# Performance work log

Hardware: AMD Instinct MI355X
Metric: run time of the kernel (lower is better)

Reference implementation:

```python
"""Hybrid decoder trunk: 4 layers of a macaron block whose token-mixing sub-layer runs
parallel head groups (Hymba-style): differential attention heads (Diff-Transformer) and
multi-scale causal pooling channel groups (PoolFormer-style), sharing one combined input
projection and one output projection.

Input  x: (BATCH, SEQ, D_MODEL) float32
Output   : (BATCH, SEQ, D_MODEL) float32
"""
import math
import jax, jax.numpy as jnp
from jax import lax

D_MODEL = 1024
BATCH = 1
SEQ = 16384
DEPTH = 4

MIX_WIDTH = D_MODEL
ATTN_WIDTH = MIX_WIDTH // 2
POOL_WIDTH = MIX_WIDTH - ATTN_WIDTH
DIFF_HEAD_DIM = 64
N_DIFF_HEADS = ATTN_WIDTH // (2 * DIFF_HEAD_DIM)
N_POOL_GROUPS = 4
POOL_GROUP_WIDTH = POOL_WIDTH // N_POOL_GROUPS
POOL_WINDOWS = (2, 4, 8, 16)
D_FF = ((8 * D_MODEL // 3 + 255) // 256) * 256
IN_WIDTH = 3 * ATTN_WIDTH + POOL_WIDTH
ROPE_THETA = 10000.0
Q_BLOCK = 128
NORM_EPS = 1e-6


def rms_norm(x, g):
    xf = x.astype(jnp.float32)
    y = xf * lax.rsqrt(jnp.mean(xf * xf, axis=-1, keepdims=True) + NORM_EPS)
    return (y * g.astype(jnp.float32)).astype(x.dtype)


def swiglu(h, w_gate, w_up, w_down):
    return (jax.nn.silu(h @ w_gate) * (h @ w_up)) @ w_down


def rope_tables(seq, dim):
    inv_freq = ROPE_THETA ** (-jnp.arange(0, dim, 2, dtype=jnp.float32) / dim)
    ang = jnp.arange(seq, dtype=jnp.float32)[:, None] * inv_freq[None, :]
    ang = jnp.concatenate([ang, ang], axis=-1)
    return jnp.cos(ang), jnp.sin(ang)


def apply_rope(t, cos, sin):
    half = t.shape[-1] // 2
    t1, t2 = t[..., :half], t[..., half:]
    rot = jnp.concatenate([-t2, t1], axis=-1)
    c = cos[None, :, None, None, :]
    s = sin[None, :, None, None, :]
    return (t.astype(jnp.float32) * c + rot.astype(jnp.float32) * s).astype(t.dtype)


def diff_attention(q, k, v, lam):
    """Causal differential attention swept over 128-query blocks.
    q, k: (B, S, H, 2, d) (maps 1 and 2), v: (B, S, H, 2d), lam: scalar.
    Returns (B, S, H, 2d) = (softmax(Q1K1^T) - lam * softmax(Q2K2^T)) V."""
    B, S, H, _, d = q.shape
    nb = S // Q_BLOCK
    scale = d ** -0.5
    kt = jnp.transpose(k, (0, 2, 3, 1, 4))
    vt = jnp.transpose(v, (0, 2, 1, 3))
    qb = (q * scale).reshape(B, nb, Q_BLOCK, H, 2, d).transpose(1, 0, 3, 4, 2, 5)
    key_pos = jnp.arange(S, dtype=jnp.int32)
    starts = jnp.arange(nb, dtype=jnp.int32) * Q_BLOCK

    def block(args):
        q_blk, start = args
        s = jnp.einsum('bhcqd,bhckd->bhcqk', q_blk, kt).astype(jnp.float32)
        q_pos = start + jnp.arange(Q_BLOCK, dtype=jnp.int32)
        mask = key_pos[None, :] <= q_pos[:, None]
        s = jnp.where(mask, s, -jnp.inf)
        p = jax.nn.softmax(s, axis=-1)
        a = p[:, :, 0] - lam * p[:, :, 1]
        return jnp.einsum('bhqk,bhke->bhqe', a.astype(v.dtype), vt)

    out = lax.map(block, (qb, starts))
    return out.transpose(1, 0, 3, 2, 4).reshape(B, S, H, 2 * d)


def pool_mixer(u, w, scale):
    """Multi-scale causal pooling: group g averages over a trailing window POOL_WINDOWS[g]
    (cumulative-sum form, count excludes positions before 0), minus the token itself,
    then a per-group linear map and a per-channel scale. u: (B, S, POOL_WIDTH)."""
    B, S, _ = u.shape
    ug = u.reshape(B, S, N_POOL_GROUPS, POOL_GROUP_WIDTH).astype(jnp.float32)
    cs = jnp.cumsum(ug, axis=1)
    cs = jnp.concatenate([jnp.zeros_like(cs[:, :1]), cs], axis=1)
    pos = jnp.arange(S, dtype=jnp.int32)[:, None]
    win = jnp.array(POOL_WINDOWS, dtype=jnp.int32)[None, :]
    lo = jnp.maximum(pos + 1 - win, 0)
    grp = jnp.arange(N_POOL_GROUPS, dtype=jnp.int32)[None, :]
    window_sum = cs[:, 1:] - cs[:, lo, grp]
    count = jnp.minimum(pos + 1, win).astype(jnp.float32)
    diff = (window_sum / count[None, :, :, None] - ug).astype(u.dtype)
    y = jnp.einsum('bsgc,gce->bsge', diff, w).reshape(B, S, POOL_WIDTH)
    return y * scale


def setup_inputs(seed: int = 0) -> dict:
    key = jax.random.key(seed)
    ks = jax.random.split(key, 24)
    f32 = jnp.float32

    def normal(k, shape, s):
        return jax.random.normal(k, shape, dtype=f32) * s

    def gain(k, shape):
        return 1.0 + normal(k, shape, 0.02)

    return {
        "x": normal(ks[0], (BATCH, SEQ, D_MODEL), 1.0),
        "ffn1_norm": gain(ks[1], (DEPTH, D_MODEL)),
        "ffn1_w_gate": normal(ks[2], (DEPTH, D_MODEL, D_FF), D_MODEL ** -0.5),
        "ffn1_w_up": normal(ks[3], (DEPTH, D_MODEL, D_FF), D_MODEL ** -0.5),
        "ffn1_w_down": normal(ks[4], (DEPTH, D_FF, D_MODEL), D_FF ** -0.5),
        "mix_norm": gain(ks[5], (DEPTH, D_MODEL)),
        "w_in": normal(ks[6], (DEPTH, D_MODEL, IN_WIDTH), D_MODEL ** -0.5),
        "lambda_q1": normal(ks[7], (DEPTH, DIFF_HEAD_DIM), 0.1),
        "lambda_k1": normal(ks[8], (DEPTH, DIFF_HEAD_DIM), 0.1),
        "lambda_q2": normal(ks[9], (DEPTH, DIFF_HEAD_DIM), 0.1),
        "lambda_k2": normal(ks[10], (DEPTH, DIFF_HEAD_DIM), 0.1),
        "subln_gain": gain(ks[11], (DEPTH, 2 * DIFF_HEAD_DIM)),
        "pool_w": normal(ks[12], (DEPTH, N_POOL_GROUPS, POOL_GROUP_WIDTH, POOL_GROUP_WIDTH), POOL_GROUP_WIDTH ** -0.5),
        "pool_scale": gain(ks[13], (DEPTH, POOL_WIDTH)),
        "w_out": normal(ks[14], (DEPTH, MIX_WIDTH, D_MODEL), MIX_WIDTH ** -0.5),
        "ffn2_norm": gain(ks[15], (DEPTH, D_MODEL)),
        "ffn2_w_gate": normal(ks[16], (DEPTH, D_MODEL, D_FF), D_MODEL ** -0.5),
        "ffn2_w_up": normal(ks[17], (DEPTH, D_MODEL, D_FF), D_MODEL ** -0.5),
        "ffn2_w_down": normal(ks[18], (DEPTH, D_FF, D_MODEL), D_FF ** -0.5),
        "final_norm": gain(ks[19], (D_MODEL,)),
    }


def reference(x, ffn1_norm, ffn1_w_gate, ffn1_w_up, ffn1_w_down, mix_norm, w_in,
              lambda_q1, lambda_k1, lambda_q2, lambda_k2, subln_gain, pool_w, pool_scale,
              w_out, ffn2_norm, ffn2_w_gate, ffn2_w_up, ffn2_w_down, final_norm):
    B, S, _ = x.shape
    H, d = N_DIFF_HEADS, DIFF_HEAD_DIM
    cos, sin = rope_tables(S, d)

    for l in range(DEPTH):
        h = rms_norm(x, ffn1_norm[l])
        x = x + 0.5 * swiglu(h, ffn1_w_gate[l], ffn1_w_up[l], ffn1_w_down[l])

        h = rms_norm(x, mix_norm[l])
        proj = h @ w_in[l]
        q = proj[..., :ATTN_WIDTH].reshape(B, S, H, 2, d)
        k = proj[..., ATTN_WIDTH:2 * ATTN_WIDTH].reshape(B, S, H, 2, d)
        v = proj[..., 2 * ATTN_WIDTH:3 * ATTN_WIDTH].reshape(B, S, H, 2 * d)
        u = proj[..., 3 * ATTN_WIDTH:]

        q = apply_rope(q, cos, sin)
        k = apply_rope(k, cos, sin)
        lam_init = 0.8 - 0.6 * math.exp(-0.3 * l)
        lam = (jnp.exp(jnp.sum(lambda_q1[l].astype(jnp.float32) * lambda_k1[l].astype(jnp.float32)))
               - jnp.exp(jnp.sum(lambda_q2[l].astype(jnp.float32) * lambda_k2[l].astype(jnp.float32)))
               + lam_init)
        o = diff_attention(q, k, v, lam)
        o = rms_norm(o, subln_gain[l]) * (1.0 - lam_init)
        o = o.reshape(B, S, ATTN_WIDTH)

        p = pool_mixer(u, pool_w[l], pool_scale[l])

        x = x + jnp.concatenate([o, p], axis=-1) @ w_out[l]

        h = rms_norm(x, ffn2_norm[l])
        x = x + 0.5 * swiglu(h, ffn2_w_gate[l], ffn2_w_up[l], ffn2_w_down[l])

    return rms_norm(x, final_norm)
```

## Files before the change

kernel.hip:

```cpp
#include <hip/hip_runtime.h>
#include <hip/hip_cooperative_groups.h>
#include <cstdio>
#include <cstdint>
namespace cg = cooperative_groups;
namespace pg8 {
#define PG8_LAS __attribute__((address_space(3)))
typedef unsigned short bf16_t;
typedef short bf16x8 __attribute__((ext_vector_type(8)));
typedef float f32x4 __attribute__((ext_vector_type(4)));
typedef unsigned u32x4 __attribute__((ext_vector_type(4)));
constexpr int BM = 256, BK = 64, HALF = 128, HTB = HALF * BK * 2  , STAGE_BYTES = 8 * HTB, NXCD = 8, WGM = 8;

__host__ __device__ __forceinline__ int lds_byte(int r, int c) { const int st = (r >> 4) * 2 + (c >> 5), rr = r & 15, cc = c & 31, ob = rr * 64 + cc * 2; return st * 1024 + (ob ^ (((ob >> 9) & 1) << 5)); }
__host__ __device__ __forceinline__ void stage_rc(int b, int& R, int& C) { const int st = b / 1024, sb = b % 1024, swz = sb ^ (((sb >> 9) & 1) << 5); R = (st >> 1) * 16 + swz / 64; C = (st & 1) * 32 + (swz % 64) / 2; }
__host__ __device__ __forceinline__ int perm32(int rho) { const int n = rho >> 4, i = rho & 15; return 8 * (i >> 2) + 4 * n + (i & 3); }

struct Unit { int pm, pn; };
struct Gemm { const bf16_t* A; const bf16_t* Bt; int M, N, K; };

struct StaticOrder {
    int nM, nN, nwg, G, c;
    __host__ __device__ void init(int M, int N, int G_, int c_) { nM = M / BM; nN = N / BM; nwg = nM * nN; G = G_; c = c_; }
    __host__ __device__ bool next(int i, Unit& u) const {
        const long L = (long)i * G + c; if (L >= nwg) return false;
// ... 163 lines not shown
    for (;;) {
        const bool has_next = S.next(ui + 1, nxt);
        const char* nA = has_next ? (const char*)g.A + (size_t)nxt.pm * tstep : cA; const char* nB = has_next ? (const char*)g.Bt + (size_t)nxt.pn * tstep : cB;
        for (int t = 0; t < nt; t += 2) {
            const bool last = (t == nt - 2);
            const char* a1 = cA + (size_t)(t + 1) * kstep;
            const char* a2 = last ? nA : cA + (size_t)(t + 2) * kstep; const char* b2 = last ? nB : cB + (size_t)(t + 2) * kstep;
            const char* a3 = a2 + kstep; const char* b3 = b2 + kstep;
            if (last && has_next) S.a_ready(nxt);
            if constexpr (SP2) {
            PG8_LDB(B0, 0, 0); PG8_LDB(B1, 0, 1); PG8_SCHED; PG8_LDA(At, 0, 0); PG8_STAGE(PG8_SA(1, 1), a1 + hstep, voffA);
            PG8_WAIT_V(8); PG8_WAIT_L(0); PG8_BAR; PG8_MMA(0, 0, At, B0); PG8_MMA(0, 1, At, B1); PG8_BAR; PG8_SCHED;
            PG8_LDA(At, 0, 1); PG8_STAGE(PG8_SB(0, 0), b2, voffB); PG8_STAGE(PG8_SB(0, 1), b2 + hstep, voffB); PG8_STAGE(PG8_SA(0, 0), a2, voffA);
            PG8_WAIT_V(8); PG8_WAIT_L(0); PG8_BAR; PG8_MMA(1, 0, At, B0); PG8_MMA(1, 1, At, B1); PG8_BAR; PG8_SCHED;
            PG8_LDB(B0, 1, 0); PG8_LDB(B1, 1, 1); PG8_SCHED; PG8_LDA(At, 1, 0); PG8_STAGE(PG8_SA(0, 1), a2 + hstep, voffA);
            PG8_WAIT_V(8); PG8_WAIT_L(0); PG8_BAR; PG8_MMA(0, 0, At, B0); PG8_MMA(0, 1, At, B1); PG8_BAR; PG8_SCHED;
            PG8_LDA(At, 1, 1); PG8_STAGE(PG8_SB(1, 0), b3, voffB); PG8_STAGE(PG8_SB(1, 1), b3 + hstep, voffB); PG8_STAGE(PG8_SA(1, 0), a3, voffA);
            PG8_WAIT_V(8); PG8_WAIT_L(0); PG8_BAR; PG8_MMA(1, 0, At, B0); PG8_MMA(1, 1, At, B1); PG8_BAR; PG8_SCHED;
            } else {
            PG8_LDB(B0, 0, 0); PG8_SCHED; PG8_LDA(At, 0, 0); PG8_STAGE(PG8_SA(1, 1), a1 + hstep, voffA);
            PG8_WAIT_L(8); PG8_BAR; PG8_WAIT_L(0); PG8_MMA(0, 0, At, B0); PG8_BAR; PG8_SCHED;
            PG8_LDB(B1, 0, 1); PG8_STAGE(PG8_SB(0, 0), b2, voffB);
            PG8_BAR; PG8_WAIT_L(0); PG8_MMA(0, 1, At, B1); PG8_BAR;
            PG8_LDA(At, 0, 1); PG8_STAGE(PG8_SA(0, 0), a2, voffA);
            PG8_BAR; PG8_WAIT_L(0); PG8_MMA(1, 0, At, B0); PG8_BAR; PG8_SCHED;
            PG8_STAGE(PG8_SB(0, 1), b2 + hstep, voffB);
            PG8_WAIT_V(6); PG8_BAR; PG8_MMA(1, 1, At, B1); PG8_BAR;
            PG8_LDB(B0, 1, 0); PG8_SCHED; PG8_LDA(At, 1, 0); PG8_STAGE(PG8_SA(0, 1), a2 + hstep, voffA);
            PG8_WAIT_L(8); PG8_BAR; PG8_WAIT_L(0); PG8_MMA(0, 0, At, B0); PG8_BAR; PG8_SCHED;
            PG8_LDB(B1, 1, 1); PG8_STAGE(PG8_SB(1, 0), b3, voffB);
            PG8_BAR; PG8_WAIT_L(0); PG8_MMA(0, 1, At, B1); PG8_BAR;
            PG8_LDA(At, 1, 1); PG8_STAGE(PG8_SA(1, 0), a3, voffA);
            PG8_BAR; PG8_WAIT_L(0); PG8_MMA(1, 0, At, B0); PG8_BAR; PG8_SCHED;
            PG8_STAGE(PG8_SB(1, 1), b3 + hstep, voffB);
            PG8_WAIT_V(6); PG8_BAR; PG8_MMA(1, 1, At, B1); PG8_BAR;
            }
        }
        if constexpr (ALIGN_EPI) { if (wr == 0) PG8_BAR; }
        if constexpr (!Epi::AFTER_DRAIN) { E(acc, cur, wr, wc, fr, fq); S.done(cur); }
        if (!has_next) break;
#pragma unroll
        for (int a = 0; a < 2; ++a)
#pragma unroll
            for (int b = 0; b < 2; ++b)
#pragma unroll
                for (int m = 0; m < 4; ++m)
#pragma unroll
                    for (int n = 0; n < 2; ++n) acc[a][b][m][n] = (f32x4){0.f, 0.f, 0.f, 0.f};
        cur = nxt; cA = nA; cB = nB; ++ui;
        if constexpr (ALIGN_EPI) { if (wr == 1) PG8_BAR; }
    }
    PG8_WAIT_V(0);
    if constexpr (!ALIGN_EPI) { if (wr == 0) PG8_BAR; }
    PG8_BAR;
    if constexpr (Epi::AFTER_DRAIN) { E.fused(acc, cur, wr, wc, fr, fq, lds, wid, lane); S.done(cur); }
#undef PG8_SA
#undef PG8_SB
#undef PG8_STAGE
#undef PG8_LDA
#undef PG8_LDB
#undef PG8_MMA
#undef PG8_WAIT_V
#undef PG8_WAIT_L
#undef PG8_BAR
#undef PG8_SCHED
}
}

#ifndef PG8_SP2
#define PG8_SP2 true
#endif
#ifndef PG8_ALIGN
#define PG8_ALIGN true
#endif
#include <hip/hip_bf16.h>
#include <cmath>
namespace attn_body {
using bf16=__hip_bfloat16;
using bf16x8=__attribute__((ext_vector_type(8)))short;
using s16x4=__attribute__((ext_vector_type(4)))short;
using f32x16=__attribute__((ext_vector_type(16)))float;
using u32x4=__attribute__((ext_vector_type(4)))unsigned;
constexpr int BATCH=1,NHEAD=16,SEQ=16384,D=64,DM=2112,DMO=1024;
constexpr int NW=8,NWA=4,QBLK=32,RB=2,QB=QBLK*RB*NWA,KVBLK=64,NQB=SEQ/QB;
constexpr int ATTN_PITCH=DM, ATTN_UNIT_ROWS=QB;
__device__ __forceinline__ int crow(int r,int hi){return (r&3)+8*(r>>2)+4*hi;}
#define SBAR() __builtin_amdgcn_sched_barrier(0)
__device__ __forceinline__ void cmask(f32x16&p0,f32x16&p1,int jb,int qrel,int hi){
  const float NEG=-INFINITY; int kb=64*jb+4*hi;
  #pragma unroll
  for(int r=0;r<16;++r){int kv=kb+(r&3)+8*(r>>2); if(kv>qrel)p0[r]=NEG; if(kv+32>qrel)p1[r]=NEG;}
}

constexpr int NSLOT=3, SLOTB=8192;
constexpr int NVSLOT=3, VSLOTB=16384;
constexpr int LDS_K=0, LDS_V=NSLOT*SLOTB, LDS_P=LDS_V+NVSLOT*VSLOTB, LDS_WS=LDS_P+2*RB*NWA*4096, WSF_STRIDE=256, LDS_BYTES=LDS_WS+NWA*WSF_STRIDE*4;
constexpr float C2=0.125f*1.4426950408889634f;
__device__ __forceinline__ void glds16(const void*gsrc,unsigned lds_dst){unsigned keep;
  asm volatile("s_mov_b32 %0, m0\n\ts_mov_b32 m0, %2\n\ts_nop 0\n\tglobal_load_lds_dwordx4 %1, off\n\ts_mov_b32 m0, %0":"=&s"(keep):"v"(gsrc),"s"(lds_dst):"memory");}
__device__ __forceinline__ float max3f(float a,float b,float c){float r;asm("v_max3_f32 %0, %1, %2, %3":"=v"(r):"v"(a),"v"(b),"v"(c));return r;}
__device__ __forceinline__ float max2f(float a,float b){float r;asm("v_max_f32_e32 %0, %1, %2":"=v"(r):"v"(a),"v"(b));return r;}
__device__ __forceinline__ float fadd_s(float a,float b){float r;asm("v_add_f32_e32 %0, %1, %2":"=v"(r):"v"(a),"v"(b));return r;}
__device__ __forceinline__ float fsub_s(float a,float b){float r;asm("v_sub_f32_e32 %0, %1, %2":"=v"(r):"v"(a),"v"(b));return r;}
typedef float f32x2_t __attribute__((ext_vector_type(2))); typedef __bf16 bf16x2_t __attribute__((ext_vector_type(2)));
__device__ __forceinline__ unsigned cvtpk_s(float lo,float hi){f32x2_t v={lo,hi};bf16x2_t b=__builtin_convertvector(v,bf16x2_t);return __builtin_bit_cast(unsigned,b);}
#define WAIT_BAR(N) asm volatile("s_waitcnt vmcnt(" #N ") lgkmcnt(0)\n\ts_barrier":::"memory")

__device__ __forceinline__ void qkt(f32x16&p0,f32x16&p1,const char*Kslot,const bf16x8*qr,const f32x16&negm,int r32,int hi){
  const char*kb=Kslot+hi*1024+r32*16;
  #pragma unroll
  for(int d0=0;d0<4;++d0){
    const bf16x8 b0=*reinterpret_cast<const bf16x8*>(kb+d0*2048);
    const bf16x8 b1=*reinterpret_cast<const bf16x8*>(kb+d0*2048+512);
    if(d0==0){p0=__builtin_amdgcn_mfma_f32_32x32x16_bf16(b0,qr[0],negm,0,0,0);p1=__builtin_amdgcn_mfma_f32_32x32x16_bf16(b1,qr[0],negm,0,0,0);}
    else{p0=__builtin_amdgcn_mfma_f32_32x32x16_bf16(b0,qr[d0],p0,0,0,0);p1=__builtin_amdgcn_mfma_f32_32x32x16_bf16(b1,qr[d0],p1,0,0,0);}}
}
typedef __attribute__((address_space(3))) const char* lds_cptr;
typedef short v4i16_t __attribute__((ext_vector_type(4)));
__device__ __forceinline__ void kload8(bf16x8*kf,lds_cptr kp){
  kf[0]=*(const __attribute__((address_space(3))) bf16x8*)(kp);      kf[1]=*(const __attribute__((address_space(3))) bf16x8*)(kp+512);
  kf[2]=*(const __attribute__((address_space(3))) bf16x8*)(kp+2048); kf[3]=*(const __attribute__((address_space(3))) bf16x8*)(kp+2560);
  kf[4]=*(const __attribute__((address_space(3))) bf16x8*)(kp+4096); kf[5]=*(const __attribute__((address_space(3))) bf16x8*)(kp+4608);
  kf[6]=*(const __attribute__((address_space(3))) bf16x8*)(kp+6144); kf[7]=*(const __attribute__((address_space(3))) bf16x8*)(kp+6656);
}
__device__ __forceinline__ void kload2(bf16x8*kf,lds_cptr kp,int j){ kf[2*j]=*(const __attribute__((address_space(3))) bf16x8*)(kp+j*2048); kf[2*j+1]=*(const __attribute__((address_space(3))) bf16x8*)(kp+j*2048+512); }
__device__ __forceinline__ s16x4 vtr(lds_cptr p){ return __builtin_bit_cast(s16x4,__builtin_amdgcn_ds_read_tr16_b64_v4i16((__attribute__((address_space(3))) v4i16_t*)p)); }
__device__ __forceinline__ float rowmax(const f32x16&p0,const f32x16&p1){
  float a=max3f(p0[0],p0[1],p1[0]),b=max3f(p0[2],p0[3],p1[1]);a=max3f(a,p1[2],p1[3]);
  #pragma unroll
  for(int r=4;r<16;r+=4){a=max3f(a,p0[r],p0[r+1]);b=max3f(b,p0[r+2],p0[r+3]);a=max3f(a,p1[r],p1[r+1]);b=max3f(b,p1[r+2],p1[r+3]);}
  const float m=max2f(a,b);
  auto rr=__builtin_amdgcn_permlane32_swap(__float_as_uint(m),__float_as_uint(m),false,false);
  return max2f(__uint_as_float(rr[0]),__uint_as_float(rr[1]));
}
__device__ __forceinline__ void pv(f32x16*o,int vb,bf16x8 pa0,bf16x8 pa1,bf16x8 pa2,bf16x8 pa3){
  #pragma unroll
  for(int d0=0;d0<2;++d0){s16x4 lo[4],hi[4];
    #pragma unroll
    for(int ks=0;ks<4;++ks){
      asm volatile("ds_read_b64_tr_b16 %0,%1 offset:%c2":"=&v"(lo[ks]):"v"(vb),"i"(d0*4096+ks*1024):"memory");
      asm volatile("ds_read_b64_tr_b16 %0,%1 offset:%c2":"=&v"(hi[ks]):"v"(vb),"i"(d0*4096+ks*1024+512):"memory");}
    asm volatile("s_waitcnt lgkmcnt(0)":::"memory");SBAR();
    #define PK(k) (bf16x8){lo[k][0],lo[k][1],lo[k][2],lo[k][3],hi[k][0],hi[k][1],hi[k][2],hi[k][3]}
    o[d0]=__builtin_amdgcn_mfma_f32_32x32x16_bf16(pa0,PK(0),o[d0],0,0,0);
    o[d0]=__builtin_amdgcn_mfma_f32_32x32x16_bf16(pa1,PK(1),o[d0],0,0,0);
    o[d0]=__builtin_amdgcn_mfma_f32_32x32x16_bf16(pa2,PK(2),o[d0],0,0,0);
    o[d0]=__builtin_amdgcn_mfma_f32_32x32x16_bf16(pa3,PK(3),o[d0],0,0,0);
    #undef PK
  }
}

#ifndef ATTN_STORE16
#define ATTN_STORE16(p,v) (*(u32x4*)(p)=(v))
#endif
template<int THRL> __device__ __forceinline__ void attn_unit(int qb,const bf16*Q,const bf16*__restrict__ K,const bf16*__restrict__ V,bf16*O,char*shm){
  int tid_=threadIdx.x; asm volatile("":"+v"(tid_)); const int tid=tid_,lane=tid&63,r32=lane&31,hi=lane>>5; const int wid=__builtin_amdgcn_readfirstlane(tid>>6);
  const int q0=qb*QB; const int wa=wid&3; const bool roleA=wid<NWA;
  const unsigned lds0=(unsigned)(uintptr_t)shm;
  float*wsf=(float*)(shm+LDS_WS)+wa*WSF_STRIDE;
  const bf16*ksrc=K+(long)lane*DM+wid*8;
  const bf16*vsrc=V+(long)(16*(wid&3)+(lane>>2))*DM+(wid>>2)*32+(lane&3)*8;
  const unsigned kdst=lds0+LDS_K+wid*1024, vdst=lds0+LDS_V+wid*1024;
  #define DMA_K(t,s3) glds16(ksrc+(long)(t)*KVBLK*DM,(unsigned)__builtin_amdgcn_readfirstlane(kdst+(s3)*SLOTB))
  #define DMA_V(t,s3) do{ const unsigned vd_=(unsigned)__builtin_amdgcn_readfirstlane(vdst+(s3)*VSLOTB); glds16(vsrc+(long)(t)*KVBLK*DM,vd_); glds16(vsrc+(long)(t)*KVBLK*DM+64,(unsigned)__builtin_amdgcn_readfirstlane(vd_+8192)); }while(0)
  const lds_cptr shm3=(lds_cptr)shm;
  typedef __attribute__((address_space(3))) char* lds_wptr; typedef __attribute__((address_space(3))) u32x4 lds_u32x4;
  const int NT=(q0+QB)/KVBLK;
  DMA_K(0,0);DMA_V(0,0);DMA_K(1,1);
  int c0=0,c1=1,c2=2;
  #define ROT3() do{ const int x_=c0; c0=c1; c1=c2; c2=x_; }while(0)
  #define PKW(P,B) cvtpk_s(P[B],P[B+1])
  #define MX3(a,b,c) __builtin_fmaxf(__builtin_fmaxf((a),(b)),(c))
  if(roleA){
    const bf16*Qw=Q+(long)(q0+wa*(QBLK*RB))*DM;
    bf16x8 qr[RB][4];
    #pragma unroll
    for(int rb=0;rb<RB;++rb)
      #pragma unroll
      for(int d0=0;d0<4;++d0)qr[rb][d0]=*reinterpret_cast<const bf16x8*>(&Qw[(long)(rb*QBLK+r32)*DM+d0*16+hi*8]);
    float mhat[RB],l_reg[RB]; f32x16 negm[RB];
    #pragma unroll
    for(int rb=0;rb<RB;++rb){mhat[rb]=0.f;l_reg[rb]=0.f;negm[rb]=f32x16{};}
    const lds_wptr pwr0=(lds_wptr)shm+LDS_P+wa*(2*RB*4096)+lane*16;
    const lds_cptr kp0=shm3+LDS_K+hi*1024+r32*16;
    WAIT_BAR(3);
    for(int t=0;t<NT;++t){
      if(t+2<NT)DMA_K(t+2,c2); if(t+1<NT)DMA_V(t+1,c1);
      bf16x8 kf[8]; kload8(kf,kp0+c0*SLOTB); SBAR();
      #pragma unroll
      for(int rb=0;rb<RB;++rb){
        f32x16 C0,C1;
        C0=__builtin_amdgcn_mfma_f32_32x32x16_bf16(kf[0],qr[rb][0],negm[rb],0,0,0); C1=__builtin_amdgcn_mfma_f32_32x32x16_bf16(kf[1],qr[rb][0],negm[rb],0,0,0);
        C0=__builtin_amdgcn_mfma_f32_32x32x16_bf16(kf[2],qr[rb][1],C0,0,0,0);       C1=__builtin_amdgcn_mfma_f32_32x32x16_bf16(kf[3],qr[rb][1],C1,0,0,0);
        C0=__builtin_amdgcn_mfma_f32_32x32x16_bf16(kf[4],qr[rb][2],C0,0,0,0);       C1=__builtin_amdgcn_mfma_f32_32x32x16_bf16(kf[5],qr[rb][2],C1,0,0,0);
        C0=__builtin_amdgcn_mfma_f32_32x32x16_bf16(kf[6],qr[rb][3],C0,0,0,0);       C1=__builtin_amdgcn_mfma_f32_32x32x16_bf16(kf[7],qr[rb][3],C1,0,0,0);
        { const int jb_=t-(NT-4); if(jb_>=0)cmask(C0,C1,jb_,wa*(QBLK*RB)+rb*QBLK+r32,hi); }
        float a=MX3(C0[0],C0[1],C1[0]),b=MX3(C0[2],C0[3],C1[1]); a=MX3(a,C1[2],C1[3]);
        #pragma unroll
        for(int r=4;r<16;r+=4){a=MX3(a,C0[r],C0[r+1]);b=MX3(b,C0[r+2],C0[r+3]);a=MX3(a,C1[r],C1[r+1]);b=MX3(b,C1[r+2],C1[r+3]);}
        float rm=__builtin_fmaxf(a,b); { auto rr=__builtin_amdgcn_permlane32_swap(__float_as_uint(rm),__float_as_uint(rm),false,false); rm=__builtin_fmaxf(__uint_as_float(rr[0]),__uint_as_float(rr[1])); }
        bool resc=false;
        if(t==0 || __any(rm>(float)THRL)){
          const float dl=(t==0)?rm:__builtin_fmaxf(rm,0.f); mhat[rb]+=dl;
          #pragma unroll
          for(int r=0;r<16;++r){C0[r]-=dl;C1[r]-=dl;}
          #pragma unroll
          for(int r=0;r<16;++r)negm[rb][r]=-mhat[rb];
          if(t!=0){ const float f=__builtin_amdgcn_exp2f(-dl); l_reg[rb]*=f; if(hi==0)wsf[64+((t&1)*RB+rb)*32+r32]=f; resc=true; } }
        if(lane==0)wsf[192+(t&1)*RB+rb]=resc?1.0f:0.0f;
        #pragma unroll
        for(int r=0;r<16;++r){C0[r]=__builtin_amdgcn_exp2f(C0[r]);C1[r]=__builtin_amdgcn_exp2f(C1[r]);}
        { float s0=C0[0]+C0[1],s1=C1[0]+C1[1];
          #pragma unroll
          for(int r=2;r<16;++r){s0+=C0[r];s1+=C1[r];}
          l_reg[rb]+=s0+s1; }
        { const u32x4 pw0=(u32x4){PKW(C0,0),PKW(C0,2),PKW(C0,4),PKW(C0,6)},pw1=(u32x4){PKW(C0,8),PKW(C0,10),PKW(C0,12),PKW(C0,14)},pw2=(u32x4){PKW(C1,0),PKW(C1,2),PKW(C1,4),PKW(C1,6)},pw3=(u32x4){PKW(C1,8),PKW(C1,10),PKW(C1,12),PKW(C1,14)};
          const lds_wptr pp_=pwr0+((t&1)*RB+rb)*4096; *(lds_u32x4*)(pp_)=pw0; *(lds_u32x4*)(pp_+1024)=pw1; *(lds_u32x4*)(pp_+2048)=pw2; *(lds_u32x4*)(pp_+3072)=pw3; }
        if(t==NT-1){ auto rr=__builtin_amdgcn_permlane32_swap(__float_as_uint(l_reg[rb]),__float_as_uint(l_reg[rb]),false,false); const float lt=__uint_as_float(rr[0])+__uint_as_float(rr[1]); if(hi==0)wsf[rb*32+r32]=lt; }
      }
      if(t+2<NT){WAIT_BAR(3);}else if(t+1<NT){WAIT_BAR(2);}else{WAIT_BAR(0);}
      ROT3();
    }
  } else {
    f32x16 o[RB][4];
    #pragma unroll
    for(int rb=0;rb<RB;++rb){o[rb][0]=f32x16{};o[rb][1]=f32x16{};o[rb][2]=f32x16{};o[rb][3]=f32x16{};}
    const lds_cptr prd0=shm3+LDS_P+wa*(2*RB*4096)+lane*16;
    const lds_cptr vp0=shm3+LDS_V+((lane>>4)&1)*32+(lane&3)*8+(4*hi+((lane&15)>>2))*64;
    #define CONSUME(tt,vs3) do{ const int par_=(tt)&1; \
      _Pragma("unroll") for(int rb=0;rb<RB;++rb){ if(wsf[192+par_*RB+rb]!=0.0f){ _Pragma("unroll") for(int d_=0;d_<4;++d_) _Pragma("unroll") for(int r=0;r<16;++r)o[rb][d_][r]*=wsf[64+(par_*RB+rb)*32+crow(r,hi)]; } } \
      const lds_cptr pp_=prd0+par_*(RB*4096); const lds_cptr vp_=vp0+(vs3)*VSLOTB; \
      _Pragma("unroll") for(int h_=0;h_<2;++h_){ bf16x8 pa_[RB][2]; s16x4 vl_[8],vh_[8]; \
        _Pragma("unroll") for(int k2_=0;k2_<2;++k2_){ const int k_=2*h_+k2_; \
          _Pragma("unroll") for(int rb=0;rb<RB;++rb)pa_[rb][k2_]=*(const __attribute__((address_space(3))) bf16x8*)(pp_+rb*4096+k_*1024); \
          _Pragma("unroll") for(int d_=0;d_<4;++d_){ vl_[d_*2+k2_]=vtr(vp_+(d_*4096+k_*1024)); vh_[d_*2+k2_]=vtr(vp_+(d_*4096+k_*1024+512)); } } \
        SBAR(); \
        _Pragma("unroll") for(int k2_=0;k2_<2;++k2_) _Pragma("unroll") for(int d_=0;d_<4;++d_){ const int i_=d_*2+k2_; const bf16x8 vf_=(bf16x8){vl_[i_][0],vl_[i_][1],vl_[i_][2],vl_[i_][3],vh_[i_][0],vh_[i_][1],vh_[i_][2],vh_[i_][3]}; \
          _Pragma("unroll") for(int rb=0;rb<RB;++rb)o[rb][d_]=__builtin_amdgcn_mfma_f32_32x32x16_bf16(pa_[rb][k2_],vf_,o[rb][d_],0,0,0); } \
        SBAR(); } }while(0)
    WAIT_BAR(3);
    for(int t=0;t<NT;++t){
      if(t+2<NT)DMA_K(t+2,c2); if(t+1<NT)DMA_V(t+1,c1);
      if(t>=1)CONSUME(t-1,c2);
      if(t+2<NT){WAIT_BAR(3);}else if(t+1<NT){WAIT_BAR(2);}else{WAIT_BAR(0);}
      ROT3();
    }
    CONSUME(NT-1,c2);
    bf16*Ow=O+(long)(q0+wa*(QBLK*RB))*DMO;
    { bf16*stg=(bf16*)(shm+LDS_P)+wa*(RB*4096);
      asm volatile("s_waitcnt lgkmcnt(0)":::"memory");
      #pragma unroll
      for(int rb=0;rb<RB;++rb){
        #pragma unroll
        for(int r=0;r<16;++r){const int orow=rb*32+crow(r,hi); const float rl=__builtin_amdgcn_rcpf(wsf[orow]);
          #pragma unroll
          for(int d0=0;d0<4;++d0)stg[orow*128+d0*32+r32]=__float2bfloat16(o[rb][d0][r]*rl);} }
      asm volatile("s_waitcnt lgkmcnt(0)":::"memory");
      #pragma unroll
      for(int i=0;i<16;++i){const int row=i*4+(lane>>4),ch=lane&15; const u32x4 v=*(const u32x4*)(stg+row*128+ch*8); ATTN_STORE16(Ow+(long)row*DMO+ch*8,v);} }
    #undef CONSUME
  }
  asm volatile("s_waitcnt lgkmcnt(0)\n\ts_barrier":::"memory");
  #undef DMA_K
  #undef DMA_V
  #undef ROT3
  #undef PKW
  #undef MX3
}
constexpr int ATTN_LDS_BYTES=LDS_BYTES;
struct AttnTensors { const bf16* Q; const bf16* K; const bf16* V; bf16* O; };
struct AttnUnit { int hc; int qb; };
struct StaticOrder {
  int vcu, G, bx;
  __device__ __forceinline__ StaticOrder(int grid,int block):vcu((grid%8==0)?(block%8)*(grid/8)+block/8:block),G(grid),bx(block){}
  __device__ __forceinline__ bool next(int i,AttnUnit&u)const{
    if(G==256){ if(i>=2)return false; const int s=vcu&31; u.hc=vcu>>5; u.qb=(i==0)?63-s:s; return true; }
    const int idx=i*G+bx; if(idx>=8*NQB)return false; u.hc=idx&7; u.qb=NQB-1-(idx>>3); return true; }
};
template<class Sched,int THRL=8> __device__ __forceinline__ void attn_phase(char*lds,const AttnTensors&T,const Sched&S){
  AttnUnit u;
  for(int i=0;S.next(i,u);++i){ const int h=u.hc>>1,c=u.hc&1;
    attn_unit<THRL>(u.qb,T.Q+h*128+c*64,T.K+h*128+c*64,T.V+h*128,T.O+u.hc*128,lds); }
}
#undef SBAR
#undef WAIT_BAR
}
constexpr int NWAVES = 8;
constexpr int M = 16384, D = 1024, FF = 2816, NGU = 2 * FF, NIN = 2048, DEPTH = 4;
constexpr size_t MiB = 1u << 20;
constexpr size_t WS_ROWSS = 1 * MiB;
constexpr size_t WS_ROPE = 2 * MiB;
constexpr size_t WS_XB = 8 * MiB;
constexpr size_t WS_H = 40 * MiB;
constexpr size_t WS_QKVU = 40 * MiB;
constexpr size_t WS_OBUF = 108 * MiB;
constexpr size_t WS_CAT = 140 * MiB;
constexpr size_t WS_W = 172 * MiB;
constexpr size_t OFF_GU1 = 0, OFF_DN1 = 11 * MiB, OFF_IN = 16 * MiB + 512 * 1024, OFF_OUT = 20 * MiB + 512 * 1024, OFF_GU2 = 22 * MiB + 512 * 1024, OFF_DN2 = 33 * MiB + 512 * 1024, W_LAYER = 39 * MiB;
constexpr size_t WS_END = WS_W + DEPTH * W_LAYER;
static_assert(attn_body::ATTN_LDS_BYTES <= 147392 && (size_t)NGU * D * 2 == 11 * MiB && (size_t)D * FF * 2 == 5 * MiB + 512 * 1024 && WS_H + (size_t)M * FF * 2 <= WS_CAT && WS_ROWSS + 16 * (size_t)M * 4 <= WS_ROPE && WS_ROPE + (size_t)M * 64 * 4 <= WS_XB, "ws map");
constexpr int LDS_BYTES = 147456;

#define LAS __attribute__((address_space(3)))
typedef unsigned short bf16;
typedef unsigned v4u __attribute__((ext_vector_type(4)));
typedef unsigned v2u __attribute__((ext_vector_type(2)));
typedef float f32x4 __attribute__((ext_vector_type(4)));
#define LDS_WAIT() asm volatile("s_waitcnt lgkmcnt(0)" ::: "memory")
__device__ __forceinline__ unsigned f2bf(float f) { unsigned u = __builtin_bit_cast(unsigned, f); return (u + 0x7fffu + ((u >> 16) & 1u)) >> 16; }
__device__ __forceinline__ unsigned pk2(float lo, float hi) { return f2bf(lo) | (f2bf(hi) << 16); }
__device__ __forceinline__ float bflo(unsigned w) { return __builtin_bit_cast(float, w << 16); }
__device__ __forceinline__ float bfhi(unsigned w) { return __builtin_bit_cast(float, w & 0xffff0000u); }
__device__ __forceinline__ float wave_sum(float v) {
#pragma unroll
    for (int o = 1; o < 64; o <<= 1) v += __shfl_xor(v, o);
    return v;
}
__device__ __forceinline__ void tr_item(const float* W, int N, int k0, int n0, const float* gk, bf16* WT, int Kd, int rbase, int rstride, int lane) {
    const int kblk = lane & 7, n4 = lane >> 3;
    const float* src = W + (size_t)(k0 + 8 * kblk) * N + n0 + 4 * n4;
    f32x4 v[8];
#pragma unroll
    for (int i = 0; i < 8; ++i) v[i] = __builtin_nontemporal_load((const f32x4*)(src + (size_t)i * N));
    if (gk) { const f32x4 g0 = *(const f32x4*)(gk + k0 + 8 * kblk), g1 = *(const f32x4*)(gk + k0 + 8 * kblk + 4);
#pragma unroll
        for (int i = 0; i < 4; ++i) { v[i] = v[i] * g0[i]; v[4 + i] = v[4 + i] * g1[i]; } }
#pragma unroll
    for (int e = 0; e < 4; ++e) { v4u o; o.x = pk2(v[0][e], v[1][e]); o.y = pk2(v[2][e], v[3][e]); o.z = pk2(v[4][e], v[5][e]); o.w = pk2(v[6][e], v[7][e]);
        *(v4u*)(WT + (size_t)(rbase + (4 * n4 + e) * rstride) * Kd + k0 + 8 * kblk) = o; }
}

#define XB_TMO      128
#define XB_XCNT(j)  (256  + 64 * (j))
#define XB_XSUB(j)  (1280 + 64 * (j))
#define XB_XGEN(j)  (2304 + 64 * (j))
#define XB_TOP      3328
#define XB_TOPGEN   3392
#define XCD_BAR_WORDS 3456
#define XB_SPIN_CAP (1u << 18)

__device__ __forceinline__ unsigned xb_ld(unsigned* p)              { return __hip_atomic_load(p, __ATOMIC_RELAXED, __HIP_MEMORY_SCOPE_AGENT); }
__device__ __forceinline__ unsigned xb_add(unsigned* p, unsigned v) { return __hip_atomic_fetch_add(p, v, __ATOMIC_RELAXED, __HIP_MEMORY_SCOPE_AGENT); }
__device__ __forceinline__ unsigned xb_xcc_id() { return (unsigned)__builtin_amdgcn_s_getreg((3 << 11) | 20) & 0xFu; }
#define XB_SPIN(cond, bar) do { unsigned _sp = 0; while (cond) { __builtin_amdgcn_s_sleep(1); \
// ... 224 lines not shown
```

Before: 5.405 ms.

## Replace producer/consumer warp split with unified per-warp flash attention

```diff
diff --git a/kernel.hip b/kernel.hip
--- a/kernel.hip
+++ b/kernel.hip
@@ -269,7 +269,7 @@
 using f32x16=__attribute__((ext_vector_type(16)))float;
 using u32x4=__attribute__((ext_vector_type(4)))unsigned;
 constexpr int BATCH=1,NHEAD=16,SEQ=16384,D=64,DM=2112,DMO=1024;
-constexpr int NW=8,NWA=4,QBLK=32,RB=2,QB=QBLK*RB*NWA,KVBLK=64,NQB=SEQ/QB;
+constexpr int NW=8,QBLK=32,QB=QBLK*NW,KVBLK=64,NQB=SEQ/QB;
 constexpr int ATTN_PITCH=DM, ATTN_UNIT_ROWS=QB;
 __device__ __forceinline__ int crow(int r,int hi){return (r&3)+8*(r>>2)+4*hi;}
 #define SBAR() __builtin_amdgcn_sched_barrier(0)
@@ -281,7 +281,7 @@
 
 constexpr int NSLOT=3, SLOTB=8192;
 constexpr int NVSLOT=3, VSLOTB=16384;
-constexpr int LDS_K=0, LDS_V=NSLOT*SLOTB, LDS_P=LDS_V+NVSLOT*VSLOTB, LDS_WS=LDS_P+2*RB*NWA*4096, WSF_STRIDE=256, LDS_BYTES=LDS_WS+NWA*WSF_STRIDE*4;
+constexpr int LDS_K=0, LDS_V=NSLOT*SLOTB, LDS_P=LDS_V+NVSLOT*VSLOTB, LDS_WS=LDS_P+NW*8192, WSF_STRIDE=64, LDS_BYTES=LDS_WS+NW*WSF_STRIDE*4;
 constexpr float C2=0.125f*1.4426950408889634f;
 __device__ __forceinline__ void glds16(const void*gsrc,unsigned lds_dst){unsigned keep;
   asm volatile("s_mov_b32 %0, m0\n\ts_mov_b32 m0, %2\n\ts_nop 0\n\tglobal_load_lds_dwordx4 %1, off\n\ts_mov_b32 m0, %0":"=&s"(keep):"v"(gsrc),"s"(lds_dst):"memory");}
@@ -342,111 +342,98 @@
 #endif
 template<int THRL> __device__ __forceinline__ void attn_unit(int qb,const bf16*Q,const bf16*__restrict__ K,const bf16*__restrict__ V,bf16*O,char*shm){
   int tid_=threadIdx.x; asm volatile("":"+v"(tid_)); const int tid=tid_,lane=tid&63,r32=lane&31,hi=lane>>5; const int wid=__builtin_amdgcn_readfirstlane(tid>>6);
-  const int q0=qb*QB; const int wa=wid&3; const bool roleA=wid<NWA;
+  const int q0=qb*QB;
   const unsigned lds0=(unsigned)(uintptr_t)shm;
-  float*wsf=(float*)(shm+LDS_WS)+wa*WSF_STRIDE;
+  float*wsf=(float*)(shm+LDS_WS)+wid*WSF_STRIDE;
   const bf16*ksrc=K+(long)lane*DM+wid*8;
   const bf16*vsrc=V+(long)(16*(wid&3)+(lane>>2))*DM+(wid>>2)*32+(lane&3)*8;
   const unsigned kdst=lds0+LDS_K+wid*1024, vdst=lds0+LDS_V+wid*1024;
   #define DMA_K(t,s3) glds16(ksrc+(long)(t)*KVBLK*DM,(unsigned)__builtin_amdgcn_readfirstlane(kdst+(s3)*SLOTB))
   #define DMA_V(t,s3) do{ const unsigned vd_=(unsigned)__builtin_amdgcn_readfirstlane(vdst+(s3)*VSLOTB); glds16(vsrc+(long)(t)*KVBLK*DM,vd_); glds16(vsrc+(long)(t)*KVBLK*DM+64,(unsigned)__builtin_amdgcn_readfirstlane(vd_+8192)); }while(0)
   const lds_cptr shm3=(lds_cptr)shm;
-  typedef __attribute__((address_space(3))) char* lds_wptr; typedef __attribute__((address_space(3))) u32x4 lds_u32x4;
   const int NT=(q0+QB)/KVBLK;
-  DMA_K(0,0);DMA_V(0,0);DMA_K(1,1);
+  DMA_K(0,0);DMA_V(0,0);DMA_K(1,1);DMA_V(1,1);
   int c0=0,c1=1,c2=2;
   #define ROT3() do{ const int x_=c0; c0=c1; c1=c2; c2=x_; }while(0)
   #define PKW(P,B) cvtpk_s(P[B],P[B+1])
   #define MX3(a,b,c) __builtin_fmaxf(__builtin_fmaxf((a),(b)),(c))
-  if(roleA){
-    const bf16*Qw=Q+(long)(q0+wa*(QBLK*RB))*DM;
-    bf16x8 qr[RB][4];
+  const bf16*Qw=Q+(long)(q0+wid*QBLK)*DM;
+  bf16x8 qr[4];
+  #pragma unroll
+  for(int d0=0;d0<4;++d0)qr[d0]=*reinterpret_cast<const bf16x8*>(&Qw[(long)r32*DM+d0*16+hi*8]);
+  float mhat=0.f,l_reg=0.f; f32x16 negm=f32x16{};
+  f32x16 o[4]; o[0]=f32x16{};o[1]=f32x16{};o[2]=f32x16{};o[3]=f32x16{};
+  const int qrel=wid*QBLK+r32;
+  const lds_cptr kp0=shm3+LDS_K+hi*1024+r32*16;
+  const lds_cptr vp0=shm3+LDS_V+((lane>>4)&1)*32+(lane&3)*8+(4*hi+((lane&15)>>2))*64;
+  WAIT_BAR(3);
+  for(int t=0;t<NT;++t){
+    if(t+2<NT){DMA_K(t+2,c2);DMA_V(t+2,c2);}
+    f32x16 C0,C1;
+    { bf16x8 kf[8]; kload8(kf,kp0+c0*SLOTB); SBAR();
+      C0=__builtin_amdgcn_mfma_f32_32x32x16_bf16(kf[0],qr[0],negm,0,0,0); C1=__builtin_amdgcn_mfma_f32_32x32x16_bf16(kf[1],qr[0],negm,0,0,0);
+      C0=__builtin_amdgcn_mfma_f32_32x32x16_bf16(kf[2],qr[1],C0,0,0,0);   C1=__builtin_amdgcn_mfma_f32_32x32x16_bf16(kf[3],qr[1],C1,0,0,0);
+      C0=__builtin_amdgcn_mfma_f32_32x32x16_bf16(kf[4],qr[2],C0,0,0,0);   C1=__builtin_amdgcn_mfma_f32_32x32x16_bf16(kf[5],qr[2],C1,0,0,0);
+      C0=__builtin_amdgcn_mfma_f32_32x32x16_bf16(kf[6],qr[3],C0,0,0,0);   C1=__builtin_amdgcn_mfma_f32_32x32x16_bf16(kf[7],qr[3],C1,0,0,0); }
+    const lds_cptr vp_=vp0+c0*VSLOTB; s16x4 vl_[8],vh_[8];
     #pragma unroll
-    for(int rb=0;rb<RB;++rb)
+    for(int k2=0;k2<2;++k2)
       #pragma unroll
-      for(int d0=0;d0<4;++d0)qr[rb][d0]=*reinterpret_cast<const bf16x8*>(&Qw[(long)(rb*QBLK+r32)*DM+d0*16+hi*8]);
-    float mhat[RB],l_reg[RB]; f32x16 negm[RB];
+      for(int d_=0;d_<4;++d_){ vl_[d_*2+k2]=vtr(vp_+(d_*4096+k2*1024)); vh_[d_*2+k2]=vtr(vp_+(d_*4096+k2*1024+512)); }
+    SBAR();
+    { const int jb_=t-(NT-4); if(jb_>=0)cmask(C0,C1,jb_,qrel,hi); }
+    float a=MX3(C0[0],C0[1],C1[0]),b=MX3(C0[2],C0[3],C1[1]); a=MX3(a,C1[2],C1[3]);
     #pragma unroll
-    for(int rb=0;rb<RB;++rb){mhat[rb]=0.f;l_reg[rb]=0.f;negm[rb]=f32x16{};}
-    const lds_wptr pwr0=(lds_wptr)shm+LDS_P+wa*(2*RB*4096)+lane*16;
-    const lds_cptr kp0=shm3+LDS_K+hi*1024+r32*16;
-    WAIT_BAR(3);
-    for(int t=0;t<NT;++t){
-      if(t+2<NT)DMA_K(t+2,c2); if(t+1<NT)DMA_V(t+1,c1);
-      bf16x8 kf[8]; kload8(kf,kp0+c0*SLOTB); SBAR();
+    for(int r=4;r<16;r+=4){a=MX3(a,C0[r],C0[r+1]);b=MX3(b,C0[r+2],C0[r+3]);a=MX3(a,C1[r],C1[r+1]);b=MX3(b,C1[r+2],C1[r+3]);}
+    float rm=__builtin_fmaxf(a,b); { auto rr=__builtin_amdgcn_permlane32_swap(__float_as_uint(rm),__float_as_uint(rm),false,false); rm=__builtin_fmaxf(__uint_as_float(rr[0]),__uint_as_float(rr[1])); }
+    if(t==0 || __any(rm>(float)THRL)){
+      const float dl=(t==0)?rm:__builtin_fmaxf(rm,0.f); mhat+=dl;
       #pragma unroll
-      for(int rb=0;rb<RB;++rb){
-        f32x16 C0,C1;
-        C0=__builtin_amdgcn_mfma_f32_32x32x16_bf16(kf[0],qr[rb][0],negm[rb],0,0,0); C1=__builtin_amdgcn_mfma_f32_32x32x16_bf16(kf[1],qr[rb][0],negm[rb],0,0,0);
-        C0=__builtin_amdgcn_mfma_f32_32x32x16_bf16(kf[2],qr[rb][1],C0,0,0,0);       C1=__builtin_amdgcn_mfma_f32_32x32x16_bf16(kf[3],qr[rb][1],C1,0,0,0);
-        C0=__builtin_amdgcn_mfma_f32_32x32x16_bf16(kf[4],qr[rb][2],C0,0,0,0);       C1=__builtin_amdgcn_mfma_f32_32x32x16_bf16(kf[5],qr[rb][2],C1,0,0,0);
-        C0=__builtin_amdgcn_mfma_f32_32x32x16_bf16(kf[6],qr[rb][3],C0,0,0,0);       C1=__builtin_amdgcn_mfma_f32_32x32x16_bf16(kf[7],qr[rb][3],C1,0,0,0);
-        { const int jb_=t-(NT-4); if(jb_>=0)cmask(C0,C1,jb_,wa*(QBLK*RB)+rb*QBLK+r32,hi); }
-        float a=MX3(C0[0],C0[1],C1[0]),b=MX3(C0[2],C0[3],C1[1]); a=MX3(a,C1[2],C1[3]);
+      for(int r=0;r<16;++r){C0[r]-=dl;C1[r]-=dl;}
+      #pragma unroll
+      for(int r=0;r<16;++r)negm[r]=-mhat;
+      if(t!=0){ const float f=__builtin_amdgcn_exp2f(-dl); l_reg*=f; if(hi==0)wsf[r32]=f; asm volatile("s_waitcnt lgkmcnt(0)":::"memory");
         #pragma unroll
-        for(int r=4;r<16;r+=4){a=MX3(a,C0[r],C0[r+1]);b=MX3(b,C0[r+2],C0[r+3]);a=MX3(a,C1[r],C1[r+1]);b=MX3(b,C1[r+2],C1[r+3]);}
-        float rm=__builtin_fmaxf(a,b); { auto rr=__builtin_amdgcn_permlane32_swap(__float_as_uint(rm),__float_as_uint(rm),false,false); rm=__builtin_fmaxf(__uint_as_float(rr[0]),__uint_as_float(rr[1])); }
-        bool resc=false;
-        if(t==0 || __any(rm>(float)THRL)){
-          const float dl=(t==0)?rm:__builtin_fmaxf(rm,0.f); mhat[rb]+=dl;
+        for(int d_=0;d_<4;++d_)
           #pragma unroll
-          for(int r=0;r<16;++r){C0[r]-=dl;C1[r]-=dl;}
-          #pragma unroll
-          for(int r=0;r<16;++r)negm[rb][r]=-mhat[rb];
-          if(t!=0){ const float f=__builtin_amdgcn_exp2f(-dl); l_reg[rb]*=f; if(hi==0)wsf[64+((t&1)*RB+rb)*32+r32]=f; resc=true; } }
-        if(lane==0)wsf[192+(t&1)*RB+rb]=resc?1.0f:0.0f;
+          for(int r=0;r<16;++r)o[d_][r]*=wsf[crow(r,hi)]; } }
+    #pragma unroll
+    for(int r=0;r<16;++r){C0[r]=__builtin_amdgcn_exp2f(C0[r]);C1[r]=__builtin_amdgcn_exp2f(C1[r]);}
+    { float s0=C0[0]+C0[1],s1=C1[0]+C1[1];
+      #pragma unroll
+      for(int r=2;r<16;++r){s0+=C0[r];s1+=C1[r];}
+      l_reg+=s0+s1; }
+    const u32x4 pw0=(u32x4){PKW(C0,0),PKW(C0,2),PKW(C0,4),PKW(C0,6)},pw1=(u32x4){PKW(C0,8),PKW(C0,10),PKW(C0,12),PKW(C0,14)},pw2=(u32x4){PKW(C1,0),PKW(C1,2),PKW(C1,4),PKW(C1,6)},pw3=(u32x4){PKW(C1,8),PKW(C1,10),PKW(C1,12),PKW(C1,14)};
+    SBAR();
+    #pragma unroll
+    for(int d_=0;d_<4;++d_){ o[d_]=__builtin_amdgcn_mfma_f32_32x32x16_bf16(__builtin_bit_cast(bf16x8,pw0),(bf16x8){vl_[d_*2][0],vl_[d_*2][1],vl_[d_*2][2],vl_[d_*2][3],vh_[d_*2][0],vh_[d_*2][1],vh_[d_*2][2],vh_[d_*2][3]},o[d_],0,0,0); }
+    #pragma unroll
+    for(int d_=0;d_<4;++d_){ o[d_]=__builtin_amdgcn_mfma_f32_32x32x16_bf16(__builtin_bit_cast(bf16x8,pw1),(bf16x8){vl_[d_*2+1][0],vl_[d_*2+1][1],vl_[d_*2+1][2],vl_[d_*2+1][3],vh_[d_*2+1][0],vh_[d_*2+1][1],vh_[d_*2+1][2],vh_[d_*2+1][3]},o[d_],0,0,0); }
+    SBAR();
+    { s16x4 wl_[8],wh_[8];
+      #pragma unroll
+      for(int k2=0;k2<2;++k2)
         #pragma unroll
-        for(int r=0;r<16;++r){C0[r]=__builtin_amdgcn_exp2f(C0[r]);C1[r]=__builtin_amdgcn_exp2f(C1[r]);}
-        { float s0=C0[0]+C0[1],s1=C1[0]+C1[1];
-          #pragma unroll
-          for(int r=2;r<16;++r){s0+=C0[r];s1+=C1[r];}
-          l_reg[rb]+=s0+s1; }
-        { const u32x4 pw0=(u32x4){PKW(C0,0),PKW(C0,2),PKW(C0,4),PKW(C0,6)},pw1=(u32x4){PKW(C0,8),PKW(C0,10),PKW(C0,12),PKW(C0,14)},pw2=(u32x4){PKW(C1,0),PKW(C1,2),PKW(C1,4),PKW(C1,6)},pw3=(u32x4){PKW(C1,8),PKW(C1,10),PKW(C1,12),PKW(C1,14)};
-          const lds_wptr pp_=pwr0+((t&1)*RB+rb)*4096; *(lds_u32x4*)(pp_)=pw0; *(lds_u32x4*)(pp_+1024)=pw1; *(lds_u32x4*)(pp_+2048)=pw2; *(lds_u32x4*)(pp_+3072)=pw3; }
-        if(t==NT-1){ auto rr=__builtin_amdgcn_permlane32_swap(__float_as_uint(l_reg[rb]),__float_as_uint(l_reg[rb]),false,false); const float lt=__uint_as_float(rr[0])+__uint_as_float(rr[1]); if(hi==0)wsf[rb*32+r32]=lt; }
-      }
-      if(t+2<NT){WAIT_BAR(3);}else if(t+1<NT){WAIT_BAR(2);}else{WAIT_BAR(0);}
-      ROT3();
-    }
-  } else {
-    f32x16 o[RB][4];
+        for(int d_=0;d_<4;++d_){ wl_[d_*2+k2]=vtr(vp_+(d_*4096+(2+k2)*1024)); wh_[d_*2+k2]=vtr(vp_+(d_*4096+(2+k2)*1024+512)); }
+      SBAR();
+      #pragma unroll
+      for(int d_=0;d_<4;++d_){ o[d_]=__builtin_amdgcn_mfma_f32_32x32x16_bf16(__builtin_bit_cast(bf16x8,pw2),(bf16x8){wl_[d_*2][0],wl_[d_*2][1],wl_[d_*2][2],wl_[d_*2][3],wh_[d_*2][0],wh_[d_*2][1],wh_[d_*2][2],wh_[d_*2][3]},o[d_],0,0,0); }
+      #pragma unroll
+      for(int d_=0;d_<4;++d_){ o[d_]=__builtin_amdgcn_mfma_f32_32x32x16_bf16(__builtin_bit_cast(bf16x8,pw3),(bf16x8){wl_[d_*2+1][0],wl_[d_*2+1][1],wl_[d_*2+1][2],wl_[d_*2+1][3],wh_[d_*2+1][0],wh_[d_*2+1][1],wh_[d_*2+1][2],wh_[d_*2+1][3]},o[d_],0,0,0); } }
+    if(t+2<NT){WAIT_BAR(3);}else{WAIT_BAR(0);}
+    ROT3();
+  }
+  { auto rr=__builtin_amdgcn_permlane32_swap(__float_as_uint(l_reg),__float_as_uint(l_reg),false,false); l_reg=__uint_as_float(rr[0])+__uint_as_float(rr[1]); }
+  if(hi==0)wsf[32+r32]=l_reg; asm volatile("s_waitcnt lgkmcnt(0)":::"memory");
+  bf16*Ow=O+(long)(q0+wid*QBLK)*DMO;
+  { bf16*stg=(bf16*)(shm+LDS_P)+wid*4096;
     #pragma unroll
-    for(int rb=0;rb<RB;++rb){o[rb][0]=f32x16{};o[rb][1]=f32x16{};o[rb][2]=f32x16{};o[rb][3]=f32x16{};}
-    const lds_cptr prd0=shm3+LDS_P+wa*(2*RB*4096)+lane*16;
-    const lds_cptr vp0=shm3+LDS_V+((lane>>4)&1)*32+(lane&3)*8+(4*hi+((lane&15)>>2))*64;
-    #define CONSUME(tt,vs3) do{ const int par_=(tt)&1; \
-      _Pragma("unroll") for(int rb=0;rb<RB;++rb){ if(wsf[192+par_*RB+rb]!=0.0f){ _Pragma("unroll") for(int d_=0;d_<4;++d_) _Pragma("unroll") for(int r=0;r<16;++r)o[rb][d_][r]*=wsf[64+(par_*RB+rb)*32+crow(r,hi)]; } } \
-      const lds_cptr pp_=prd0+par_*(RB*4096); const lds_cptr vp_=vp0+(vs3)*VSLOTB; \
-      _Pragma("unroll") for(int h_=0;h_<2;++h_){ bf16x8 pa_[RB][2]; s16x4 vl_[8],vh_[8]; \
-        _Pragma("unroll") for(int k2_=0;k2_<2;++k2_){ const int k_=2*h_+k2_; \
-          _Pragma("unroll") for(int rb=0;rb<RB;++rb)pa_[rb][k2_]=*(const __attribute__((address_space(3))) bf16x8*)(pp_+rb*4096+k_*1024); \
-          _Pragma("unroll") for(int d_=0;d_<4;++d_){ vl_[d_*2+k2_]=vtr(vp_+(d_*4096+k_*1024)); vh_[d_*2+k2_]=vtr(vp_+(d_*4096+k_*1024+512)); } } \
-        SBAR(); \
-        _Pragma("unroll") for(int k2_=0;k2_<2;++k2_) _Pragma("unroll") for(int d_=0;d_<4;++d_){ const int i_=d_*2+k2_; const bf16x8 vf_=(bf16x8){vl_[i_][0],vl_[i_][1],vl_[i_][2],vl_[i_][3],vh_[i_][0],vh_[i_][1],vh_[i_][2],vh_[i_][3]}; \
-          _Pragma("unroll") for(int rb=0;rb<RB;++rb)o[rb][d_]=__builtin_amdgcn_mfma_f32_32x32x16_bf16(pa_[rb][k2_],vf_,o[rb][d_],0,0,0); } \
-        SBAR(); } }while(0)
-    WAIT_BAR(3);
-    for(int t=0;t<NT;++t){
-      if(t+2<NT)DMA_K(t+2,c2); if(t+1<NT)DMA_V(t+1,c1);
-      if(t>=1)CONSUME(t-1,c2);
-      if(t+2<NT){WAIT_BAR(3);}else if(t+1<NT){WAIT_BAR(2);}else{WAIT_BAR(0);}
-      ROT3();
-    }
-    CONSUME(NT-1,c2);
-    bf16*Ow=O+(long)(q0+wa*(QBLK*RB))*DMO;
-    { bf16*stg=(bf16*)(shm+LDS_P)+wa*(RB*4096);
-      asm volatile("s_waitcnt lgkmcnt(0)":::"memory");
+    for(int r=0;r<16;++r){const int orow=crow(r,hi); const float rl=__builtin_amdgcn_rcpf(wsf[32+orow]);
       #pragma unroll
-      for(int rb=0;rb<RB;++rb){
-        #pragma unroll
-        for(int r=0;r<16;++r){const int orow=rb*32+crow(r,hi); const float rl=__builtin_amdgcn_rcpf(wsf[orow]);
-          #pragma unroll
-          for(int d0=0;d0<4;++d0)stg[orow*128+d0*32+r32]=__float2bfloat16(o[rb][d0][r]*rl);} }
-      asm volatile("s_waitcnt lgkmcnt(0)":::"memory");
-      #pragma unroll
-      for(int i=0;i<16;++i){const int row=i*4+(lane>>4),ch=lane&15; const u32x4 v=*(const u32x4*)(stg+row*128+ch*8); ATTN_STORE16(Ow+(long)row*DMO+ch*8,v);} }
-    #undef CONSUME
-  }
+      for(int d0=0;d0<4;++d0)stg[orow*128+d0*32+r32]=__float2bfloat16(o[d0][r]*rl);}
+    asm volatile("s_waitcnt lgkmcnt(0)":::"memory");
+    #pragma unroll
+    for(int i=0;i<8;++i){const int row=i*4+(lane>>4),ch=lane&15; const u32x4 v=*(const u32x4*)(stg+row*128+ch*8); ATTN_STORE16(Ow+(long)row*DMO+ch*8,v);} }
   asm volatile("s_waitcnt lgkmcnt(0)\n\ts_barrier":::"memory");
   #undef DMA_K
   #undef DMA_V
```

After: 5.261 ms. 2.7% less time.
